# Performance work log

Hardware: AMD Instinct MI355X
Metric: run time of the kernel (lower is better)

## Reference

```python
"""Hybrid bidirectional encoder layer with parallel head groups (2-D neighbourhood attention heads + bidirectional order-2 Hyena long-convolution channel groups), post-LayerNorm with DeepNorm residual scaling, and a gated ConvFFN channel mixer. The same weights are applied to two request batches.

Inputs:  x_prompt (BATCH, SEQ, D_MODEL), x_sample (DEC_BATCH, DEC_SEQ, D_MODEL), per-layer weights stacked on a leading DEPTH axis.
Outputs: (y_prompt (BATCH, SEQ, D_MODEL), y_sample (DEC_BATCH, DEC_SEQ, D_MODEL)).
"""
import math
import jax, jax.numpy as jnp
from jax import lax
import numpy as np

D_MODEL = 1024
BATCH = 16
SEQ = 2048
DEPTH = 1
DEC_BATCH = 4
DEC_SEQ = 4096

GRID_W = 64
MIX_WIDTH = D_MODEL
ATTN_WIDTH = D_MODEL // 2
HYENA_WIDTH = MIX_WIDTH - ATTN_WIDTH
HEAD_DIM = 64
N_ATTN_HEADS = ATTN_WIDTH // HEAD_DIM
NA_ROWS_MAX = 8
NA_COLS = 16
HYENA_ORDER = 2
N_FILTERS = HYENA_ORDER - 1
FILTER_EMB = 33
FILTER_HIDDEN = 64
FILTER_INNER = 2
DECAY_TARGET = 1e-2
FAST_DECAY_PCT = 0.3
SLOW_DECAY_PCT = 1.5
MAX_DECAY = math.log(DECAY_TARGET) / FAST_DECAY_PCT
MIN_DECAY = math.log(DECAY_TARGET) / SLOW_DECAY_PCT
SHORT_CONV = 3
D_FF = 2816
FFN_CONV = 3
ALPHA = (2 * DEPTH) ** 0.25
BETA = (8 * DEPTH) ** -0.25
LN_EPS = 1e-5
RMS_EPS = 1e-6


def _layer_norm(x, g, b):
    x32 = x.astype(jnp.float32)
    mu = jnp.mean(x32, -1, keepdims=True)
    var = jnp.mean(jnp.square(x32 - mu), -1, keepdims=True)
    y = (x32 - mu) * lax.rsqrt(var + LN_EPS)
    return (y * g.astype(jnp.float32) + b.astype(jnp.float32)).astype(x.dtype)


def _rms_norm(x, g):
    x32 = x.astype(jnp.float32)
    y = x32 * lax.rsqrt(jnp.mean(jnp.square(x32), -1, keepdims=True) + RMS_EPS)
    return (y * g.astype(jnp.float32)).astype(x.dtype)


def _dwconv3(u, w, b):
    up = jnp.pad(u, ((0, 0), (1, 1), (0, 0)))
    return up[:, :-2] * w[0] + up[:, 1:-1] * w[1] + up[:, 2:] * w[2] + b


def _neighbourhood_attention(q, k, v, rpb):
    bsz, seq_len, _ = q.shape
    rows = seq_len // GRID_W
    kr = min(NA_ROWS_MAX, rows)
    shp = (bsz, rows, GRID_W, N_ATTN_HEADS, HEAD_DIM)
    q = q.reshape(shp) * (HEAD_DIM ** -0.5)
    k = k.reshape(shp)
    v = v.reshape(shp)
    r = np.arange(rows)
    row_idx = np.clip(r - kr // 2, 0, rows - kr)[:, None] + np.arange(kr)[None, :]
    c = np.arange(GRID_W)
    col_start = np.clip(c - NA_COLS // 2, 0, GRID_W - NA_COLS)
    col_mask = (c[None, :] >= col_start[:, None]) & (c[None, :] < col_start[:, None] + NA_COLS)
    dr = (row_idx - r[:, None]) + (NA_ROWS_MAX - 1)
    dc = np.clip(c[None, :] - c[:, None], -(NA_COLS - 1), NA_COLS - 1) + (NA_COLS - 1)
    bias = rpb[:, dr[:, None, :, None], dc[None, :, None, :]]
    k_blk = jnp.take(k, row_idx, axis=1)
    v_blk = jnp.take(v, row_idx, axis=1)
    s = jnp.einsum("brqhd,brikhd->bhrqik", q, k_blk).astype(jnp.float32)
    s = jnp.where(col_mask[None, None, None, :, None, :], s + bias.astype(jnp.float32)[None], -jnp.inf)
    p = jax.nn.softmax(s.reshape(s.shape[:4] + (kr * GRID_W,)), axis=-1).reshape(s.shape)
    o = jnp.einsum("bhrqik,brikhd->brqhd", p.astype(v.dtype), v_blk)
    return o.reshape(bsz, seq_len, N_ATTN_HEADS * HEAD_DIM)


def _hyena_filter_spectrum(seq_len, w1, b1, freq, w_inner, b_inner, w3):
    f32 = jnp.float32
    w1, b1, freq, w_inner, b_inner, w3 = (a.astype(f32) for a in (w1, b1, freq, w_inner, b_inner, w3))
    t = jnp.linspace(0.0, 1.0, seq_len, dtype=f32)[:, None]
    bands = (FILTER_EMB - 1) // 2
    freqs = jnp.linspace(1e-4, bands - 1, bands, dtype=f32)
    ang = (2.0 * math.pi * jnp.arange(seq_len, dtype=f32) / seq_len)[:, None] * freqs[None, :]
    z = jnp.concatenate([t, jnp.cos(ang), -jnp.sin(ang)], axis=-1)
    h = jnp.sin(freq * (z @ w1 + b1))
    for i in range(FILTER_INNER):
        h = jnp.sin(freq * (h @ w_inner[i] + b_inner[i]))
    h = (h @ w3).reshape(seq_len, 2, N_FILTERS, HYENA_WIDTH)
    deltas = jnp.abs(jnp.linspace(MIN_DECAY, MAX_DECAY, HYENA_WIDTH, dtype=f32))
    decay = jnp.exp(-t * deltas[None, :])
    h = h * decay[:, None, None, :]
    h_fwd, h_bwd = h[:, 0], h[:, 1]
    kern = jnp.concatenate([h_fwd, jnp.zeros_like(h_fwd[:1]), h_bwd[:0:-1]], axis=0)
    return jnp.fft.rfft(kern, axis=0)


def _hyena_mixer(u3, short_w, short_b, w1, b1, freq, w_inner, b_inner, w3, fbias):
    seq_len = u3.shape[1]
    uc = _dwconv3(u3, short_w, short_b)
    gates = [uc[..., o * HYENA_WIDTH:(o + 1) * HYENA_WIDTH].astype(jnp.float32) for o in range(HYENA_ORDER)]
    z = uc[..., HYENA_ORDER * HYENA_WIDTH:].astype(jnp.float32)
    kf = _hyena_filter_spectrum(seq_len, w1, b1, freq, w_inner, b_inner, w3)
    fb = fbias.astype(jnp.float32)
    for o, gate in enumerate(reversed(gates[1:])):
        z = z * gate
        zf = jnp.fft.rfft(z, n=2 * seq_len, axis=1)
        z = jnp.fft.irfft(zf * kf[:, o][None], n=2 * seq_len, axis=1)[:, :seq_len] + z * fb[o]
    return (z * gates[0]).astype(u3.dtype)


def _encoder_layer(x, w_in, short_w, short_b, rpb, filt_w1, filt_b1, filt_freq, filt_w_inner,
                   filt_b_inner, filt_w3, filt_bias, g_attn, g_hyena, w_out, ln1_g, ln1_b,
                   ffn_w_in, ffn_conv_w, ffn_conv_b, ffn_w_out, ln2_g, ln2_b):
    proj = jnp.einsum("bld,de->ble", x, w_in)
    q = proj[..., :ATTN_WIDTH]
    k = proj[..., ATTN_WIDTH:2 * ATTN_WIDTH]
    v = proj[..., 2 * ATTN_WIDTH:3 * ATTN_WIDTH]
    attn = _neighbourhood_attention(q, k, v, rpb)
    hy = _hyena_mixer(proj[..., 3 * ATTN_WIDTH:], short_w, short_b, filt_w1, filt_b1, filt_freq,
                      filt_w_inner, filt_b_inner, filt_w3, filt_bias)
    merged = jnp.concatenate([_rms_norm(attn, g_attn), _rms_norm(hy, g_hyena)], axis=-1)
    x = _layer_norm(ALPHA * x + merged @ w_out, ln1_g, ln1_b)
    u = _dwconv3(x @ ffn_w_in, ffn_conv_w, ffn_conv_b)
    hid = u[..., :D_FF] * jax.nn.gelu(u[..., D_FF:], approximate=False)
    x = _layer_norm(ALPHA * x + hid @ ffn_w_out, ln2_g, ln2_b)
    return x


def _trunk(x, params):
    for layer in range(DEPTH):
        x = _encoder_layer(x, *[p[layer] for p in params])
    return x


def setup_inputs(seed: int = 0) -> dict:
    key = jax.random.key(seed)
    ks = jax.random.split(key, 26)
    f32 = jnp.float32

    def nrm(k, shape, scale):
        return jax.random.normal(k, shape, f32) * scale

    n_proj = 3 * ATTN_WIDTH + (HYENA_ORDER + 1) * HYENA_WIDTH
    n_hy = (HYENA_ORDER + 1) * HYENA_WIDTH
    return {
        "x_prompt": nrm(ks[0], (BATCH, SEQ, D_MODEL), 1.0),
        "x_sample": nrm(ks[1], (DEC_BATCH, DEC_SEQ, D_MODEL), 1.0),
        "w_in": nrm(ks[2], (DEPTH, D_MODEL, n_proj), D_MODEL ** -0.5),
        "short_w": nrm(ks[3], (DEPTH, SHORT_CONV, n_hy), SHORT_CONV ** -0.5),
        "short_b": nrm(ks[4], (DEPTH, n_hy), 0.02),
        "rpb": nrm(ks[5], (DEPTH, N_ATTN_HEADS, 2 * NA_ROWS_MAX - 1, 2 * NA_COLS - 1), 0.1),
        "filt_w1": nrm(ks[6], (DEPTH, FILTER_EMB, FILTER_HIDDEN), FILTER_EMB ** -0.5),
        "filt_b1": nrm(ks[7], (DEPTH, FILTER_HIDDEN), 0.1),
        "filt_freq": 1.0 + nrm(ks[8], (DEPTH, FILTER_HIDDEN), 0.05),
        "filt_w_inner": nrm(ks[9], (DEPTH, FILTER_INNER, FILTER_HIDDEN, FILTER_HIDDEN), FILTER_HIDDEN ** -0.5),
        "filt_b_inner": nrm(ks[10], (DEPTH, FILTER_INNER, FILTER_HIDDEN), 0.1),
        "filt_w3": nrm(ks[11], (DEPTH, FILTER_HIDDEN, 2 * N_FILTERS * HYENA_WIDTH), FILTER_HIDDEN ** -0.5),
        "filt_bias": nrm(ks[12], (DEPTH, N_FILTERS, HYENA_WIDTH), 1.0),
        "g_attn": 1.0 + nrm(ks[13], (DEPTH, ATTN_WIDTH), 0.02),
        "g_hyena": 1.0 + nrm(ks[14], (DEPTH, HYENA_WIDTH), 0.02),
        "w_out": nrm(ks[15], (DEPTH, MIX_WIDTH, D_MODEL), MIX_WIDTH ** -0.5 * BETA),
        "ln1_g": 1.0 + nrm(ks[16], (DEPTH, D_MODEL), 0.02),
        "ln1_b": nrm(ks[17], (DEPTH, D_MODEL), 0.02),
        "ffn_w_in": nrm(ks[18], (DEPTH, D_MODEL, 2 * D_FF), D_MODEL ** -0.5),
        "ffn_conv_w": nrm(ks[19], (DEPTH, FFN_CONV, 2 * D_FF), FFN_CONV ** -0.5),
        "ffn_conv_b": nrm(ks[20], (DEPTH, 2 * D_FF), 0.02),
        "ffn_w_out": nrm(ks[21], (DEPTH, D_FF, D_MODEL), D_FF ** -0.5 * BETA),
        "ln2_g": 1.0 + nrm(ks[22], (DEPTH, D_MODEL), 0.02),
        "ln2_b": nrm(ks[23], (DEPTH, D_MODEL), 0.02),
    }


def reference(x_prompt, x_sample, w_in, short_w, short_b, rpb, filt_w1, filt_b1, filt_freq,
              filt_w_inner, filt_b_inner, filt_w3, filt_bias, g_attn, g_hyena, w_out, ln1_g, ln1_b,
              ffn_w_in, ffn_conv_w, ffn_conv_b, ffn_w_out, ln2_g, ln2_b):
    params = (w_in, short_w, short_b, rpb, filt_w1, filt_b1, filt_freq, filt_w_inner, filt_b_inner,
              filt_w3, filt_bias, g_attn, g_hyena, w_out, ln1_g, ln1_b, ffn_w_in, ffn_conv_w,
              ffn_conv_b, ffn_w_out, ln2_g, ln2_b)
    y_prompt = _trunk(x_prompt, params)
    y_sample = _trunk(x_sample, params)
    return (y_prompt, y_sample)
```

## Files before the change

### kernel.hip

```cpp
#include <hip/hip_runtime.h>
#include <hip/hip_cooperative_groups.h>
#include <cstdio>
#include <cstdint>
namespace cg = cooperative_groups;
namespace pg8 {
#define PG8_LAS __attribute__((address_space(3)))
typedef unsigned short bf16_t;
typedef short bf16x8 __attribute__((ext_vector_type(8)));
typedef float f32x4 __attribute__((ext_vector_type(4)));
typedef unsigned u32x4 __attribute__((ext_vector_type(4)));
constexpr int BM = 256, BK = 64, HALF = 128, HTB = HALF * BK * 2  , STAGE_BYTES = 8 * HTB, NXCD = 8, WGM = 8;

__host__ __device__ __forceinline__ int lds_byte(int r, int c) { const int st = (r >> 4) * 2 + (c >> 5), rr = r & 15, cc = c & 31, ob = rr * 64 + cc * 2; return st * 1024 + (ob ^ (((ob >> 9) & 1) << 5)); }
__host__ __device__ __forceinline__ void stage_rc(int b, int& R, int& C) { const int st = b / 1024, sb = b % 1024, swz = sb ^ (((sb >> 9) & 1) << 5); R = (st >> 1) * 16 + swz / 64; C = (st & 1) * 32 + (swz % 64) / 2; }
__host__ __device__ __forceinline__ int perm32(int rho) { const int n = rho >> 4, i = rho & 15; return 8 * (i >> 2) + 4 * n + (i & 3); }

struct Unit { int pm, pn; };
struct Gemm { const bf16_t* A; const bf16_t* Bt; int M, N, K; };

struct StaticOrder {
    int nM, nN, nwg, G, c;
    __host__ __device__ void init(int M, int N, int G_, int c_) { nM = M / BM; nN = N / BM; nwg = nM * nN; G = G_; c = c_; }
    __host__ __device__ bool next(int i, Unit& u) const {
        const long L = (long)i * G + c; if (L >= nwg) return false;
// ... 283 lines not shown
            asm volatile("s_waitcnt vmcnt(0)" ::: "memory");
        }
    }
    __syncthreads();
}

struct Args { const float* in[24]; float* out; unsigned char* ws; int ph_lo, ph_hi, li, pad; };
enum { I_XP = 0, I_XS, I_WIN, I_SW, I_SB, I_RPB, I_FW1, I_FB1, I_FFREQ, I_FWI, I_FBI, I_FW3, I_FBIAS, I_GA, I_GH, I_WOUT, I_LN1G, I_LN1B, I_FFW1, I_FFCW, I_FFCB, I_FFW2, I_LN2G, I_LN2B };

__device__ __forceinline__ void p0_transpose_item(const float* W, int K, int N, bf16_t* WT, LAS float* scr, int item, int lane) {
    const int nblk = N / 32, kb = item / nblk, nb = item % nblk, k0 = 64 * kb, n0 = 32 * nb;
#pragma unroll 8
    for (int i = 0; i < 32; ++i) { const int kk = 2 * i + (lane >> 5); scr[kk * 33 + (lane & 31)] = W[(size_t)(k0 + kk) * N + n0 + (lane & 31)]; }
    LDS_WAIT();
    const int c = lane & 7;
#pragma unroll
    for (int j = 0; j < 4; ++j) { const int n = (lane >> 3) + 8 * j; const LAS float* s = scr + (8 * c) * 33 + n;
        u32x4 o; o.x = pk2(s[0 * 33], s[1 * 33]); o.y = pk2(s[2 * 33], s[3 * 33]); o.z = pk2(s[4 * 33], s[5 * 33]); o.w = pk2(s[6 * 33], s[7 * 33]);
        *(u32x4*)(WT + (size_t)(n0 + n) * K + k0 + 8 * c) = o; }
    LDS_WAIT();
}

template <int L>
__device__ __forceinline__ void filter_unit(const Args& A, bf16_t* Rg, LAS unsigned char* lds, int chunk, int tid) {
    constexpr int NP = 8;
    LAS float* Z = (LAS float*)lds;
    LAS float* H1 = Z + NP * 36;
    LAS float* H2 = H1 + NP * 65;
    const float* w1 = A.in[I_FW1]; const float* b1 = A.in[I_FB1]; const float* fq = A.in[I_FFREQ];
    const float* wi = A.in[I_FWI]; const float* bi = A.in[I_FBI]; const float* w3 = A.in[I_FW3];
    const int t0 = chunk * NP;
    if (tid < NP * 33) {
        const int p = tid / 33, f = tid % 33, t = t0 + p; float val;
        if (f == 0) val = (float)t / (float)(L - 1);
        else { const int k = (f - 1) & 15; const float fr = 1e-4f + (float)k * ((15.0f - 1e-4f) / 15.0f); const float tr = ((float)t / (float)L) * fr; val = (f <= 16) ? sin_turns(tr + 0.25f) : -sin_turns(tr); }
        Z[p * 36 + f] = val;
    }
    __syncthreads();
    const int p_ = tid >> 6, j_ = tid & 63; const float fqj = fq[j_];
    { float a = b1[j_];
#pragma unroll 3
      for (int f = 0; f < 33; ++f) a += Z[p_ * 36 + f] * w1[f * 64 + j_];
      H1[p_ * 65 + j_] = fast_sin(fqj * a); }
    __syncthreads();
    { float a = bi[j_];
#pragma unroll 8
      for (int f = 0; f < 64; ++f) a += H1[p_ * 65 + f] * wi[f * 64 + j_];
      H2[p_ * 65 + j_] = fast_sin(fqj * a); }
    __syncthreads();
    { float a = bi[64 + j_];
#pragma unroll 8
      for (int f = 0; f < 64; ++f) a += H2[p_ * 65 + f] * wi[4096 + f * 64 + j_];
      H1[p_ * 65 + j_] = fast_sin(fqj * a); }
    __syncthreads();
    const int c = tid;
    float af[NP], ab[NP];
#pragma unroll
    for (int p = 0; p < NP; ++p) { af[p] = 0.f; ab[p] = 0.f; }
#pragma unroll 4
    for (int k = 0; k < 64; ++k) { const float wf = w3[k * 1024 + c], wb = w3[k * 1024 + 512 + c];
#pragma unroll
        for (int p = 0; p < NP; ++p) { const float h = H1[p * 65 + k]; af[p] += h * wf; ab[p] += h * wb; } }
    const float MIN_DECAY = -3.0701134573253945f, MAX_DECAY = -15.350567286626973f;
    const float delta = fabsf(MIN_DECAY + (float)c * ((MAX_DECAY - MIN_DECAY) / 511.0f));
    bf16_t* c0 = Rg + (size_t)c * (4 * L); bf16_t* c1 = c0 + 2 * L;
#pragma unroll
    for (int p = 0; p < NP; ++p) { const int t = t0 + p; const float tl = (float)t / (float)(L - 1); const float dec = __expf(-tl * delta);
        const bf16_t hf = (bf16_t)(pk2(af[p] * dec, 0.f) & 0xffffu), hb = (bf16_t)(pk2(ab[p] * dec, 0.f) & 0xffffu);
        c0[L - t] = hf; c1[L - t - 1] = hf;
        if (t >= 1) { c0[L + t] = hb; c1[L + t - 1] = hb; } else { c0[0] = 0; c1[2 * L - 1] = 0; } }
    __syncthreads();
}

__device__ __forceinline__ void p0_prologue(const Args& A, LAS unsigned char* lds, int tid, int wave, int lane) {
    unsigned char* ws = A.ws;
    const int bx = blockIdx.x, G = gridDim.x;
    for (int u = bx; u < 768; u += G) { if (u < 256) filter_unit<L_P>(A, (bf16_t*)(ws + WS_FILT_P), lds, u, tid); else filter_unit<L_S>(A, (bf16_t*)(ws + WS_FILT_S), lds, u - 256, tid); }
    __syncthreads();
    LAS float* scr = (LAS float*)(lds + wave * 16384);
    const int gw = bx * 8 + wave, NGW = G * 8;
    constexpr int I1 = 16 * 96, I2 = 16 * 32, I3 = 16 * 176, I4 = 44 * 32;
    for (int it = gw; it < I1 + I2 + I3 + I4; it += NGW) {
        int r = it;
        if (r < I1) { p0_transpose_item(A.in[I_WIN], 1024, 3072, (bf16_t*)(ws + WS_WIN), scr, r, lane); continue; } r -= I1;
        if (r < I2) { p0_transpose_item(A.in[I_WOUT], 1024, 1024, (bf16_t*)(ws + WS_WOUT), scr, r, lane); continue; } r -= I2;
        if (r < I3) { p0_transpose_item(A.in[I_FFW1], 1024, 5632, (bf16_t*)(ws + WS_WF1), scr, r, lane); continue; } r -= I3;
        p0_transpose_item(A.in[I_FFW2], 2816, 1024, (bf16_t*)(ws + WS_WF2), scr, r, lane);
    }
    bf16_t* xb = (bf16_t*)(ws + WS_XB);
    for (int m = gw; m < T_TOK; m += NGW) {
        const float* xr = (m < TOK_P) ? (A.in[I_XP] + (size_t)m * DM) : (A.in[I_XS] + (size_t)(m - TOK_P) * DM);
        const f32x4* x4 = (const f32x4*)xr + lane; u32x2* o = (u32x2*)(xb + (size_t)m * DM) + lane;
#pragma unroll
        for (int j = 0; j < 4; ++j) { const f32x4 v = x4[64 * j]; u32x2 w; w.x = pk2(v.x, v.y); w.y = pk2(v.z, v.w); o[64 * j] = w; }
    }
}

__device__ __forceinline__ s16x4 tr_read(unsigned lds_addr) { s16x4 r; asm volatile("ds_read_b64_tr_b16 %0, %1\n\ts_waitcnt lgkmcnt(0)" : "=&v"(r) : "v"(lds_addr) : "memory"); return r; }

__device__ constexpr bool att_need(int QT, int kt, int i) { return QT == 0 ? (kt == 0 || i < 4) : (kt == 1 || i >= 12); }
template <int KT, int ST>
__device__ __forceinline__ void att_pv_step(const f32x16 (&s)[2], f32x16 (&o)[2], unsigned abase) {
    u32x4 w;
    w.x = pk2(s[KT][8 * ST + 0], s[KT][8 * ST + 1]); w.y = pk2(s[KT][8 * ST + 2], s[KT][8 * ST + 3]);
    w.z = pk2(s[KT][8 * ST + 4], s[KT][8 * ST + 5]); w.w = pk2(s[KT][8 * ST + 6], s[KT][8 * ST + 7]);
    const bf16x8 pf = __builtin_bit_cast(bf16x8, w);
    s16x4 l0, h0, l1, h1;
    constexpr int OFF = (32 * KT + 16 * ST) * 144;
    asm volatile("ds_read_b64_tr_b16 %0, %4 offset:%5\n\tds_read_b64_tr_b16 %1, %4 offset:%6\n\tds_read_b64_tr_b16 %2, %4 offset:%7\n\tds_read_b64_tr_b16 %3, %4 offset:%8\n\ts_waitcnt lgkmcnt(0)"
                 : "=&v"(l0), "=&v"(h0), "=&v"(l1), "=&v"(h1) : "v"(abase), "i"(OFF), "i"(OFF + 8 * 144), "i"(OFF + 64), "i"(OFF + 64 + 8 * 144) : "memory");
    const bf16x8 v0 = __builtin_shufflevector(l0, h0, 0, 1, 2, 3, 4, 5, 6, 7), v1 = __builtin_shufflevector(l1, h1, 0, 1, 2, 3, 4, 5, 6, 7);
    o[0] = MFMA32(v0, pf, o[0]); o[1] = MFMA32(v1, pf, o[1]);
}
template <int QT>
__device__ __forceinline__ void attn_pass(const bf16_t* proj, const LAS float* bl, LAS unsigned char* vl, int tok0, int seqbase, int r, int r0, int h, int lane, LAS unsigned char* odst, float& ssout) {
    const int rr = lane & 31, hh = lane >> 5;
    bf16x8 qf[4];
// ... 115 lines not shown
}

__device__ __forceinline__ void hyprep_unit(const bf16_t* proj, const float* sw, const float* sb, bf16_t* vT, bf16_t* x0T, LAS unsigned char* lds, int u, int tid) {
    const int tok0 = 64 * u; int L, s_tile, seqbase;
    if (u < 512) { L = 2048; s_tile = (u & 31) * 64; seqbase = (u >> 5) * 2048; } else { const int v = u - 512; L = 4096; s_tile = (v & 63) * 64; seqbase = TOK_P + (v >> 6) * 4096; }
    LAS unsigned* VL = (LAS unsigned*)lds;
    LAS unsigned* XL = VL + 512 * 33;
    const int tslot = tid >> 7, cgp = tid & 127, c = 4 * cgp;
    f32x4 w[3][3], bb[3];
#pragma unroll
    for (int st = 0; st < 3; ++st) {
#pragma unroll
        for (int k = 0; k < 3; ++k) w[st][k] = *(const f32x4*)(sw + k * 1536 + st * 512 + c);
        bb[st] = *(const f32x4*)(sb + st * 512 + c); }
#pragma unroll 1
    for (int half = 0; half < 2; ++half) {
        const int tb = 16 * tslot + 8 * half;
        const int sbeg = s_tile + tb;
        const bf16_t* pbase = proj + (size_t)(tok0 + tb) * NPROJ + 1536 + c;
        u32x2 raw[10][3];
#pragma unroll
        for (int rI = 0; rI < 10; ++rI) { const int sp = sbeg + rI - 1; const bool ok = (sp >= 0) && (sp < L);
#pragma unroll
            for (int st = 0; st < 3; ++st) { u32x2 t = {0u, 0u}; if (ok) t = *(const u32x2*)(pbase + (ptrdiff_t)(rI - 1) * NPROJ + st * 512); raw[rI][st] = t; } }
        f32x4 vprev, xprev;
#pragma unroll
        for (int i = 0; i < 8; ++i) {
            f32x4 uc[3];
#pragma unroll
            for (int st = 0; st < 3; ++st) {
                const f32x4 p0 = {bflo(raw[i][st].x), bfhi(raw[i][st].x), bflo(raw[i][st].y), bfhi(raw[i][st].y)};
                const f32x4 p1 = {bflo(raw[i + 1][st].x), bfhi(raw[i + 1][st].x), bflo(raw[i + 1][st].y), bfhi(raw[i + 1][st].y)};
                const f32x4 p2 = {bflo(raw[i + 2][st].x), bfhi(raw[i + 2][st].x), bflo(raw[i + 2][st].y), bfhi(raw[i + 2][st].y)};
                uc[st] = w[st][0] * p0 + w[st][1] * p1 + w[st][2] * p2 + bb[st]; }
            const f32x4 vv = uc[2] * uc[1];
            if (i & 1) { const int tp = (tb + i) >> 1;
#pragma unroll
                for (int e = 0; e < 4; ++e) { VL[(c + e) * 33 + tp] = pk2(vprev[e], vv[e]); XL[(c + e) * 33 + tp] = pk2(xprev[e], uc[0][e]); } }
            vprev = vv; xprev = uc[0];
        }
    }
    __syncthreads();
    const size_t obase = (size_t)512 * seqbase + s_tile;
    for (int it = tid; it < 2 * 512 * 8; it += 512) { const int arr = it >> 12, row = (it >> 3) & 511, ch = it & 7;
        const LAS unsigned* src = (arr ? XL : VL) + row * 33 + 4 * ch; u32x4 v; v.x = src[0]; v.y = src[1]; v.z = src[2]; v.w = src[3];
        *(u32x4*)((arr ? x0T : vT) + obase + (size_t)row * L + 8 * ch) = v; }
    __syncthreads();
}

template <int L, int B>
__device__ __forceinline__ void toeplitz_unit(const bf16_t* Rg, const bf16_t* vT, bf16_t* hyT, const bf16_t* x0T, const float* fbias, LAS unsigned char* lds, int c, size_t kind_base, int tid, int wave, int lane) {
    constexpr int NB = L / 64, T1PT = 32 / B, PAD = T1PT - 1, NTILES = NB / T1PT, NTW = NTILES / 8;
    constexpr int VROWS = (NB + 2 * PAD) * B, VBYTES = VROWS * 144;
    LAS unsigned char* Vl = lds;
    LAS unsigned* E = (LAS unsigned*)(lds + VBYTES);
    LAS unsigned* O = E + L + 16;
    const bf16_t* vch = vT + kind_base + (size_t)c * L;
    bf16_t* hch = hyT + kind_base + (size_t)c * L;
    const bf16_t* xch = x0T + kind_base + (size_t)c * L;
    for (int idx = tid; idx < NB * B * 8; idx += 512) { const int ch = idx & 7, row = idx >> 3, b = row % B, s1 = row / B;
        const u32x4 v = *(const u32x4*)(vch + (size_t)b * 512 * L + 64 * s1 + 8 * ch);
        *(LAS u32x4*)(Vl + ((s1 + PAD) * B + b) * 144 + 16 * ch) = v; }
    for (int idx = tid; idx < 2 * PAD * B * 9; idx += 512) { const int ch = idx % 9, row = idx / 9; const int rrow = row < PAD * B ? row : (NB * B + row);
        *(LAS u32x4*)(Vl + rrow * 144 + 16 * ch) = (u32x4){0u, 0u, 0u, 0u}; }
    { const u32x4* src = (const u32x4*)(Rg + (size_t)c * 4 * L);
      for (int idx = tid; idx < L / 2; idx += 512) { const int cp = idx / (L / 4), k = idx % (L / 4); const u32x4 v = src[idx]; *(LAS u32x4*)((cp ? O : E) + 4 * k) = v; } }
    __syncthreads();
    const int rr = lane & 31, hh = lane >> 5;
    const LAS unsigned* fb = ((rr & 1) ? O : E) + ((L + 8 * hh - rr - (rr & 1)) >> 1);
    f32x16 acc[NTW][2];
#pragma unroll
    for (int i = 0; i < NTW; ++i)
#pragma unroll
        for (int m = 0; m < 2; ++m)
#pragma unroll
            for (int k = 0; k < 16; ++k) acc[i][m][k] = 0.f;
    const int t1l = rr / B, bcol = rr % B;
    const int dlo = T1PT * wave - (NB - 1), dhi = T1PT * (wave + 8 * (NTW - 1)) + T1PT - 1;
    for (int d = dlo; d <= dhi; ++d) {
        bf16x8 F[6];
#pragma unroll
        for (int q = 0; q < 6; ++q) { const LAS unsigned* p = fb - 8 * (4 * d - 3 + q); u32x4 w; w.x = p[0]; w.y = p[1]; w.z = p[2]; w.w = p[3]; F[q] = __builtin_bit_cast(bf16x8, w); }
#pragma unroll
        for (int i = 0; i < NTW; ++i) { const int j = wave + 8 * i;
            if (d >= T1PT * j - (NB - 1) && d <= T1PT * j + T1PT - 1) {
                const LAS unsigned char* vb = Vl + ((T1PT * j + t1l - d + PAD) * B + bcol) * 144 + 16 * hh;
#pragma unroll
                for (int kt = 0; kt < 4; ++kt) { const bf16x8 bf = *(const LAS bf16x8*)(vb + 32 * kt);
#pragma unroll
                    for (int mt = 0; mt < 2; ++mt) acc[i][mt] = MFMA32(F[2 * mt - kt + 3], bf, acc[i][mt]); }
            } }
    }
    const float fbv = fbias[c];
#pragma unroll
    for (int i = 0; i < NTW; ++i) { const int j = wave + 8 * i, t1 = T1PT * j + t1l;
#pragma unroll
        for (int mt = 0; mt < 2; ++mt)
#pragma unroll
            for (int g = 0; g < 4; ++g) { const int t0 = 32 * mt + 8 * g + 4 * hh;
                const u32x2 vv = *(const LAS u32x2*)(Vl + ((t1 + PAD) * B + bcol) * 144 + 2 * t0);
                const size_t go = (size_t)bcol * 512 * L + 64 * t1 + t0;
                const u32x2 xv = *(const u32x2*)(xch + go);
                const float y0 = (acc[i][mt][4 * g + 0] + fbv * bflo(vv.x)) * bflo(xv.x), y1 = (acc[i][mt][4 * g + 1] + fbv * bfhi(vv.x)) * bfhi(xv.x);
                const float y2 = (acc[i][mt][4 * g + 2] + fbv * bflo(vv.y)) * bflo(xv.y), y3 = (acc[i][mt][4 * g + 3] + fbv * bfhi(vv.y)) * bfhi(xv.y);
                u32x2 w; w.x = pk2(y0, y1); w.y = pk2(y2, y3);
                *(u32x2*)(hch + go) = w; } }
    __syncthreads();
}

__device__ __forceinline__ void hynorm_unit(const bf16_t* hyT, const float* g_hy, bf16_t* merged, LAS unsigned char* lds, int u, int tid, int wave, int lane) {
    const int tok0 = 64 * u; int L, s_tile, seqbase;
    if (u < 512) { L = 2048; s_tile = (u & 31) * 64; seqbase = (u >> 5) * 2048; } else { const int v = u - 512; L = 4096; s_tile = (v & 63) * 64; seqbase = TOK_P + (v >> 6) * 4096; }
    LAS unsigned char* HL = lds;
    LAS float* ssq = (LAS float*)(lds + 512 * 144);
// ... 20 lines not shown
        *(u32x4*)(orow + 8 * k8) = w; }
    __syncthreads();
}

__device__ __forceinline__ void ln_rows(float* io, bf16_t* ob, const float* g, const float* b, int gw, int NGW, int lane) {
    f32x4 gv[4], bv[4];
#pragma unroll
    for (int j = 0; j < 4; ++j) { gv[j] = ((const f32x4*)g)[lane + 64 * j]; bv[j] = ((const f32x4*)b)[lane + 64 * j]; }
    for (int m = gw; m < T_TOK; m += NGW) {
        f32x4* xr = (f32x4*)(io + (size_t)m * DM) + lane;
        f32x4 v[4]; float s = 0.f;
#pragma unroll
        for (int j = 0; j < 4; ++j) { v[j] = xr[64 * j]; s += (v[j].x + v[j].y) + (v[j].z + v[j].w); }
        const float mean = wave_sum(s) * (1.f / DM); float s2 = 0.f;
#pragma unroll
        for (int j = 0; j < 4; ++j) { v[j] = v[j] - mean; s2 += (v[j].x * v[j].x + v[j].y * v[j].y) + (v[j].z * v[j].z + v[j].w * v[j].w); }
        const float rstd = 1.f / sqrtf(wave_sum(s2) * (1.f / DM) + LN_EPS_F);
#pragma unroll
        for (int j = 0; j < 4; ++j) { const f32x4 y = v[j] * rstd * gv[j] + bv[j]; xr[64 * j] = y;
            if (ob) { u32x2 w; w.x = pk2(y.x, y.y); w.y = pk2(y.z, y.w); ((u32x2*)(ob + (size_t)m * DM))[lane + 64 * j] = w; } }
    }
}

__device__ __forceinline__ void convgelu_chunk(const bf16_t* U, bf16_t* H, const float* cw, const float* cb, int L, int gtid, int nthreads) {
    constexpr int NG = DFF / 4, RUN = 16;
    const int nitems = (CHUNK / RUN) * NG;
    for (int it = gtid; it < nitems; it += nthreads) {
        const int g = it % NG, run = it / NG, c = 4 * g, t0 = run * RUN, s0 = t0 % L;
        f32x4 wa[3], wg[3];
#pragma unroll
        for (int k = 0; k < 3; ++k) { wa[k] = *(const f32x4*)(cw + k * NFF + c); wg[k] = *(const f32x4*)(cw + k * NFF + DFF + c); }
        const f32x4 ba = *(const f32x4*)(cb + c), bg = *(const f32x4*)(cb + DFF + c);
        const bf16_t* ua = U + (size_t)t0 * NFF + c; const bf16_t* ug = ua + DFF;
        f32x4 pa, pg, ca, cg_, na, ng;
        { u32x2 a = {0u, 0u}, b = {0u, 0u}; if (s0 > 0) { a = *(const u32x2*)(ua - NFF); b = *(const u32x2*)(ug - NFF); }
          pa = (f32x4){bflo(a.x), bfhi(a.x), bflo(a.y), bfhi(a.y)}; pg = (f32x4){bflo(b.x), bfhi(b.x), bflo(b.y), bfhi(b.y)};
          a = *(const u32x2*)(ua); b = *(const u32x2*)(ug);
          ca = (f32x4){bflo(a.x), bfhi(a.x), bflo(a.y), bfhi(a.y)}; cg_ = (f32x4){bflo(b.x), bfhi(b.x), bflo(b.y), bfhi(b.y)}; }
#pragma unroll 4
        for (int i = 0; i < RUN; ++i) {
            u32x2 a = {0u, 0u}, b = {0u, 0u}; if (s0 + i + 1 < L) { a = *(const u32x2*)(ua + (size_t)(i + 1) * NFF); b = *(const u32x2*)(ug + (size_t)(i + 1) * NFF); }
            na = (f32x4){bflo(a.x), bfhi(a.x), bflo(a.y), bfhi(a.y)}; ng = (f32x4){bflo(b.x), bfhi(b.x), bflo(b.y), bfhi(b.y)};
            const f32x4 va = wa[0] * pa + wa[1] * ca + wa[2] * na + ba, vg = wg[0] * pg + wg[1] * cg_ + wg[2] * ng + bg;
            const pg8::f32x2 g01 = pg8::gelu_pk((pg8::f32x2){vg[0], vg[1]}), g23 = pg8::gelu_pk((pg8::f32x2){vg[2], vg[3]});
            const f32x4 hv = va * (f32x4){g01.x, g01.y, g23.x, g23.y};
            u32x2 w; w.x = pk2(hv[0], hv[1]); w.y = pk2(hv[2], hv[3]);
            *(u32x2*)(H + (size_t)(t0 + i) * DFF + c) = w;
            pa = ca; pg = cg_; ca = na; cg_ = ng;
        }
    }
}

constexpr int NPHASE = 15;
__global__ void __launch_bounds__(512) fwd_kernel(Args A) {
    extern __shared__ __attribute__((aligned(16))) unsigned char lds_raw[];
    LAS unsigned char* lds = (LAS unsigned char*)lds_raw;
    cg::grid_group grid = cg::this_grid();
    const int tid = threadIdx.x, lane = tid & 63, wave = __builtin_amdgcn_readfirstlane(tid >> 6);
    const int bx = blockIdx.x, G = gridDim.x;
    unsigned char* ws = A.ws;
    bf16_t* xb = (bf16_t*)(ws + WS_XB); bf16_t* merged = xb;
    bf16_t* proj = (bf16_t*)(ws + WS_PROJ);
    bf16_t* vT = (bf16_t*)A.out; bf16_t* x0T = vT + (size_t)T_TOK * HYW; bf16_t* hyT = x0T + (size_t)T_TOK * HYW;
    bf16_t* x1b = (bf16_t*)(ws + WS_X1B); bf16_t* ubuf = (bf16_t*)(ws + WS_U); bf16_t* hbuf = (bf16_t*)(ws + WS_HID);
    const int lo = A.ph_lo, hi = A.ph_hi;
    volatile LAS unsigned* bst = (volatile LAS unsigned*)(lds + LDS_BYTES - 64);
    if (tid < 16) bst[tid] = 0u;
    __syncthreads();
    XcdBarrier xbar = xcd_barrier_post((unsigned*)ws + A.li * XCD_BAR_WORDS, bst);
#ifndef PHASE_MASK
// ... 7 lines not shown
#ifndef CG_SEAMS
#define CG_SEAMS 1
#endif
#define SEAM(k) do { if (IN(k) && IN((k) + 1)) { if ((k) < CG_SEAMS) grid.sync(); else xcd_barrier(xbar); } } while (0)
#ifdef EXTRA_SYNCS
    for (int i_ = 0; i_ < EXTRA_SYNCS; ++i_) grid.sync();
#endif
    if (IN(0)) REPS(0) { p0_prologue(A, lds, tid, wave, lane); }
    SEAM(0);
    if (IN(1)) REPS(1) { pg8::Gemm g{xb, (const bf16_t*)(ws + WS_WIN), T_TOK, NPROJ, DM}; pg8::StaticOrder S; S.init(T_TOK, NPROJ, G, bx);
        pg8::EpiBf16<0> E{proj, NPROJ, nullptr, 0, 0, 1.f};
        pg8::gemm_phase<pg8::EpiBf16<0>, pg8::StaticOrder, true, true>(lds, g, S, E); }
    SEAM(1);
    if (IN(2)) {
#ifndef ATT_REPS
#define ATT_REPS 1
#endif
        for (int rep_ = 0; rep_ < ATT_REPS; ++rep_) { if (G == 256) { for (int i = 0; i < 3; ++i) attn_unit(proj, A.in[I_RPB], A.in[I_GA], merged, lds, 96 * (bx & 7) + (bx >> 3) + 32 * i, wave, lane); }
            else { for (int u = bx; u < 768; u += G) attn_unit(proj, A.in[I_RPB], A.in[I_GA], merged, lds, u, wave, lane); } }
        REPS(20) for (int u = bx; u < 768; u += G) hyprep_unit(proj, A.in[I_SW], A.in[I_SB], vT, x0T, lds, u, tid);
    }
    SEAM(2);
    if (IN(3)) {
        REPS(3) for (int u = bx; u < 1024; u += G) {
            if (u < 512) toeplitz_unit<L_P, 16>((const bf16_t*)(ws + WS_FILT_P), vT, hyT, x0T, A.in[I_FBIAS], lds, u, 0, tid, wave, lane);
            else toeplitz_unit<L_S, 4>((const bf16_t*)(ws + WS_FILT_S), vT, hyT, x0T, A.in[I_FBIAS], lds, u - 512, (size_t)512 * TOK_P, tid, wave, lane);
        }
    }
    SEAM(3);
    if (IN(4)) REPS(4) { for (int u = bx; u < 768; u += G) hynorm_unit(hyT, A.in[I_GH], merged, lds, u, tid, wave, lane); }
    SEAM(4);
    if (IN(5)) REPS(5) {
        { pg8::Gemm g{merged, (const bf16_t*)(ws + WS_WOUT), TOK_P, DM, DM}; pg8::StaticOrder S; S.init(TOK_P, DM, G, bx);
          pg8::EpiAxpyF32 E{A.in[I_XP], A.out, DM, ALPHA_F};
          pg8::gemm_phase<pg8::EpiAxpyF32, pg8::StaticOrder, true, true>(lds, g, S, E); }
        { pg8::Gemm g{merged + (size_t)TOK_P * DM, (const bf16_t*)(ws + WS_WOUT), T_TOK - TOK_P, DM, DM}; pg8::StaticOrder S; S.init(T_TOK - TOK_P, DM, G, bx);
          pg8::EpiAxpyF32 E{A.in[I_XS], A.out + (size_t)TOK_P * DM, DM, ALPHA_F};
          pg8::gemm_phase<pg8::EpiAxpyF32, pg8::StaticOrder, true, true>(lds, g, S, E); }
    }
    SEAM(5);
    if (IN(6)) ln_rows(A.out, x1b, A.in[I_LN1G], A.in[I_LN1B], bx * 8 + wave, G * 8, lane);
    SEAM(6);
#pragma unroll
    for (int k = 0; k < NCHUNK + 1; ++k) {
        const int ph = 7 + 2 * k;
        if (IN(ph)) {
            if (k >= 1) { pg8::Gemm g{hbuf, (const bf16_t*)(ws + WS_WF2), CHUNK, DM, DFF}; pg8::StaticOrder S; S.init(CHUNK, DM, G, bx);
                float* o = A.out + (size_t)(k - 1) * CHUNK * DM; pg8::EpiAxpyF32 E{o, o, DM, ALPHA_F};
                pg8::gemm_phase<pg8::EpiAxpyF32, pg8::StaticOrder, true, true>(lds, g, S, E); }
            if (k < NCHUNK) REPS(7 + 100 * k) { pg8::Gemm g{x1b + (size_t)k * CHUNK * DM, (const bf16_t*)(ws + WS_WF1), CHUNK, NFF, DM}; pg8::StaticOrder S; S.init(CHUNK, NFF, G, bx);
                pg8::EpiBf16<0> E{ubuf, NFF, nullptr, 0, 0, 1.f};
                pg8::gemm_phase<pg8::EpiBf16<0>, pg8::StaticOrder, true, true>(lds, g, S, E); }
        }
        SEAM(ph);
        if (k < NCHUNK) {
            if (IN(ph + 1)) REPS(8 + 100 * k) convgelu_chunk(ubuf, hbuf, A.in[I_FFCW], A.in[I_FFCB], k < 2 ? L_P : L_S, bx * 512 + tid, G * 512);
            SEAM(ph + 1);
        }
    }
    if (IN(14)) ln_rows(A.out, nullptr, A.in[I_LN2G], A.in[I_LN2B], bx * 8 + wave, G * 8, lane);
#undef IN
#undef SEAM
}

#ifndef MK_PER_PHASE
#define MK_PER_PHASE 0
#endif
extern "C" void kernel_launch(void* const* d_in, const int* in_sizes, int n_in, void* d_out, int out_size, void* d_ws, size_t ws_size, hipStream_t stream) {
    static int grid = 0;
    if (grid == 0) {
        if (n_in != 24 || out_size != T_TOK * DM || ws_size < WS_NEED) { fprintf(stderr, "kernel_launch: unexpected shapes n_in %d out %d ws %zu\n", n_in, out_size, ws_size); grid = -1; return; }
        int dev = 0, cus = 0, per_cu = 0;
        hipGetDevice(&dev); hipDeviceGetAttribute(&cus, hipDeviceAttributeMultiprocessorCount, dev);
        if (hipFuncSetAttribute((const void*)fwd_kernel, hipFuncAttributeMaxDynamicSharedMemorySize, LDS_BYTES) != hipSuccess) { fprintf(stderr, "hipFuncSetAttribute failed\n"); grid = -1; return; }
        if (hipOccupancyMaxActiveBlocksPerMultiprocessor(&per_cu, (const void*)fwd_kernel, 512, LDS_BYTES) != hipSuccess || per_cu < 1) { fprintf(stderr, "occupancy query: %d\n", per_cu); per_cu = 1; }
        (void)hipGetLastError();
        grid = cus * 1;
        fprintf(stderr, "kernel_launch: grid %d (cus %d, per_cu %d) ws %zu\n", grid, cus, per_cu, ws_size);
    }
// ... 21 lines not shown
```

Baseline: 2.418 ms.

## Batch filter MLP per 32 positions, halve filter storage, prefetch Toeplitz operands, widen convgelu

The Hyena filter generator now handles 32 positions per unit (five accumulators per thread) and writes a single reversed filter copy per channel with vector stores. The odd-shifted copy is rebuilt in LDS inside the Toeplitz unit instead of being stored in global memory. The Toeplitz inner loop now keeps filter fragments in registers as a sliding window and double-buffers the V operand loads. The conv-GELU pass processes 8 channels per thread with 128-bit loads, and the input cast handles two rows per iteration with branchless boundary loads. Together these cut redundant global traffic, filter-generation passes and LDS-load latency, at the cost of higher register pressure and an extra LDS pass plus barrier in the Toeplitz setup.

```diff
diff --git a/kernel.hip b/kernel.hip
--- a/kernel.hip
+++ b/kernel.hip
@@ -329,65 +329,79 @@
 }
 
 template <int L>
-__device__ __forceinline__ void filter_unit(const Args& A, bf16_t* Rg, LAS unsigned char* lds, int chunk, int tid) {
-    constexpr int NP = 8;
+__device__ __forceinline__ void filter_unit(const Args& A, bf16_t* Rg, LAS unsigned char* lds, int unit, int tid) {
+    constexpr int NP = 33;
     LAS float* Z = (LAS float*)lds;
     LAS float* H1 = Z + NP * 36;
     LAS float* H2 = H1 + NP * 65;
     const float* w1 = A.in[I_FW1]; const float* b1 = A.in[I_FB1]; const float* fq = A.in[I_FFREQ];
     const float* wi = A.in[I_FWI]; const float* bi = A.in[I_FBI]; const float* w3 = A.in[I_FW3];
-    const int t0 = chunk * NP;
-    if (tid < NP * 33) {
-        const int p = tid / 33, f = tid % 33, t = t0 + p; float val;
+    const int t0 = unit * 32;
+    for (int idx = tid; idx < NP * 33; idx += 512) {
+        const int p = idx / 33, f = idx % 33, t = min(t0 + p, L - 1); float val;
         if (f == 0) val = (float)t / (float)(L - 1);
         else { const int k = (f - 1) & 15; const float fr = 1e-4f + (float)k * ((15.0f - 1e-4f) / 15.0f); const float tr = ((float)t / (float)L) * fr; val = (f <= 16) ? sin_turns(tr + 0.25f) : -sin_turns(tr); }
         Z[p * 36 + f] = val;
     }
     __syncthreads();
-    const int p_ = tid >> 6, j_ = tid & 63; const float fqj = fq[j_];
-    { float a = b1[j_];
-#pragma unroll 3
-      for (int f = 0; f < 33; ++f) a += Z[p_ * 36 + f] * w1[f * 64 + j_];
-      H1[p_ * 65 + j_] = fast_sin(fqj * a); }
-    __syncthreads();
-    { float a = bi[j_];
-#pragma unroll 8
-      for (int f = 0; f < 64; ++f) a += H1[p_ * 65 + f] * wi[f * 64 + j_];
-      H2[p_ * 65 + j_] = fast_sin(fqj * a); }
-    __syncthreads();
-    { float a = bi[64 + j_];
-#pragma unroll 8
-      for (int f = 0; f < 64; ++f) a += H2[p_ * 65 + f] * wi[4096 + f * 64 + j_];
-      H1[p_ * 65 + j_] = fast_sin(fqj * a); }
+    const int pg = tid >> 6, j_ = tid & 63; const float fqj = fq[j_];
+    { float a0 = b1[j_], a1 = a0, a2 = a0, a3 = a0, a4 = a0;
+#pragma unroll 11
+      for (int f = 0; f < 33; ++f) { const float w = w1[f * 64 + j_]; a0 += Z[pg * 36 + f] * w; a1 += Z[(pg + 8) * 36 + f] * w; a2 += Z[(pg + 16) * 36 + f] * w; a3 += Z[(pg + 24) * 36 + f] * w; a4 += Z[32 * 36 + f] * w; }
+      H1[pg * 65 + j_] = fast_sin(fqj * a0); H1[(pg + 8) * 65 + j_] = fast_sin(fqj * a1); H1[(pg + 16) * 65 + j_] = fast_sin(fqj * a2); H1[(pg + 24) * 65 + j_] = fast_sin(fqj * a3); if (pg == 0) H1[32 * 65 + j_] = fast_sin(fqj * a4); }
+    __syncthreads();
+    { float a0 = bi[j_], a1 = a0, a2 = a0, a3 = a0, a4 = a0;
+#pragma unroll 16
+      for (int f = 0; f < 64; ++f) { const float w = wi[f * 64 + j_]; a0 += H1[pg * 65 + f] * w; a1 += H1[(pg + 8) * 65 + f] * w; a2 += H1[(pg + 16) * 65 + f] * w; a3 += H1[(pg + 24) * 65 + f] * w; a4 += H1[32 * 65 + f] * w; }
+      H2[pg * 65 + j_] = fast_sin(fqj * a0); H2[(pg + 8) * 65 + j_] = fast_sin(fqj * a1); H2[(pg + 16) * 65 + j_] = fast_sin(fqj * a2); H2[(pg + 24) * 65 + j_] = fast_sin(fqj * a3); if (pg == 0) H2[32 * 65 + j_] = fast_sin(fqj * a4); }
+    __syncthreads();
+    { float a0 = bi[64 + j_], a1 = a0, a2 = a0, a3 = a0, a4 = a0;
+#pragma unroll 16
+      for (int f = 0; f < 64; ++f) { const float w = wi[4096 + f * 64 + j_]; a0 += H2[pg * 65 + f] * w; a1 += H2[(pg + 8) * 65 + f] * w; a2 += H2[(pg + 16) * 65 + f] * w; a3 += H2[(pg + 24) * 65 + f] * w; a4 += H2[32 * 65 + f] * w; }
+      H1[pg * 65 + j_] = fast_sin(fqj * a0); H1[(pg + 8) * 65 + j_] = fast_sin(fqj * a1); H1[(pg + 16) * 65 + j_] = fast_sin(fqj * a2); H1[(pg + 24) * 65 + j_] = fast_sin(fqj * a3); if (pg == 0) H1[32 * 65 + j_] = fast_sin(fqj * a4); }
     __syncthreads();
     const int c = tid;
-    float af[NP], ab[NP];
-#pragma unroll
-    for (int p = 0; p < NP; ++p) { af[p] = 0.f; ab[p] = 0.f; }
+    float af[NP], ab[32];
+#pragma unroll
+    for (int p = 0; p < NP; ++p) af[p] = 0.f;
+#pragma unroll
+    for (int p = 0; p < 32; ++p) ab[p] = 0.f;
 #pragma unroll 4
     for (int k = 0; k < 64; ++k) { const float wf = w3[k * 1024 + c], wb = w3[k * 1024 + 512 + c];
 #pragma unroll
-        for (int p = 0; p < NP; ++p) { const float h = H1[p * 65 + k]; af[p] += h * wf; ab[p] += h * wb; } }
+        for (int p = 0; p < NP; ++p) { const float h = H1[p * 65 + k]; af[p] += h * wf; if (p < 32) ab[p] += h * wb; } }
     const float MIN_DECAY = -3.0701134573253945f, MAX_DECAY = -15.350567286626973f;
     const float delta = fabsf(MIN_DECAY + (float)c * ((MAX_DECAY - MIN_DECAY) / 511.0f));
-    bf16_t* c0 = Rg + (size_t)c * (4 * L); bf16_t* c1 = c0 + 2 * L;
-#pragma unroll
-    for (int p = 0; p < NP; ++p) { const int t = t0 + p; const float tl = (float)t / (float)(L - 1); const float dec = __expf(-tl * delta);
-        const bf16_t hf = (bf16_t)(pk2(af[p] * dec, 0.f) & 0xffffu), hb = (bf16_t)(pk2(ab[p] * dec, 0.f) & 0xffffu);
-        c0[L - t] = hf; c1[L - t - 1] = hf;
-        if (t >= 1) { c0[L + t] = hb; c1[L + t - 1] = hb; } else { c0[0] = 0; c1[2 * L - 1] = 0; } }
+#pragma unroll
+    for (int p = 0; p < NP; ++p) { const float tl = (float)(t0 + p) / (float)(L - 1); const float dec = __expf(-tl * delta); af[p] *= dec; if (p < 32) ab[p] *= dec; }
+    if (t0 == 0) ab[0] = af[0];
+    if (t0 + 32 == L) af[32] = 0.f;
+    bf16_t* R = Rg + (size_t)c * (2 * L);
+#pragma unroll
+    for (int q = 0; q < 4; ++q) { u32x4 w;
+        w.x = pk2(af[32 - 8 * q], af[31 - 8 * q]); w.y = pk2(af[30 - 8 * q], af[29 - 8 * q]); w.z = pk2(af[28 - 8 * q], af[27 - 8 * q]); w.w = pk2(af[26 - 8 * q], af[25 - 8 * q]);
+        *(u32x4*)(R + L - t0 - 32 + 8 * q) = w;
+        u32x4 v; v.x = pk2(ab[8 * q], ab[8 * q + 1]); v.y = pk2(ab[8 * q + 2], ab[8 * q + 3]); v.z = pk2(ab[8 * q + 4], ab[8 * q + 5]); v.w = pk2(ab[8 * q + 6], ab[8 * q + 7]);
+        *(u32x4*)(R + L + t0 + 8 * q) = v; }
     __syncthreads();
 }
 
 __device__ __forceinline__ void p0_prologue(const Args& A, LAS unsigned char* lds, int tid, int wave, int lane) {
     unsigned char* ws = A.ws;
     const int bx = blockIdx.x, G = gridDim.x;
-    for (int u = bx; u < 768; u += G) { if (u < 256) filter_unit<L_P>(A, (bf16_t*)(ws + WS_FILT_P), lds, u, tid); else filter_unit<L_S>(A, (bf16_t*)(ws + WS_FILT_S), lds, u - 256, tid); }
+#ifndef F_REPS
+#define F_REPS 1
+#define W_REPS 1
+#define X_REPS 1
+#define T_REPS 1
+#define CG_REPS 1
+#endif
+    for (int rep_ = 0; rep_ < F_REPS; ++rep_) for (int u = bx; u < 192; u += G) { if (u < 64) filter_unit<L_P>(A, (bf16_t*)(ws + WS_FILT_P), lds, u, tid); else filter_unit<L_S>(A, (bf16_t*)(ws + WS_FILT_S), lds, u - 64, tid); }
     __syncthreads();
     LAS float* scr = (LAS float*)(lds + wave * 16384);
     const int gw = bx * 8 + wave, NGW = G * 8;
     constexpr int I1 = 16 * 96, I2 = 16 * 32, I3 = 16 * 176, I4 = 44 * 32;
-    for (int it = gw; it < I1 + I2 + I3 + I4; it += NGW) {
+    for (int rep_ = 0; rep_ < W_REPS; ++rep_) for (int it = gw; it < I1 + I2 + I3 + I4; it += NGW) {
         int r = it;
         if (r < I1) { p0_transpose_item(A.in[I_WIN], 1024, 3072, (bf16_t*)(ws + WS_WIN), scr, r, lane); continue; } r -= I1;
         if (r < I2) { p0_transpose_item(A.in[I_WOUT], 1024, 1024, (bf16_t*)(ws + WS_WOUT), scr, r, lane); continue; } r -= I2;
@@ -395,11 +409,18 @@
         p0_transpose_item(A.in[I_FFW2], 2816, 1024, (bf16_t*)(ws + WS_WF2), scr, r, lane);
     }
     bf16_t* xb = (bf16_t*)(ws + WS_XB);
-    for (int m = gw; m < T_TOK; m += NGW) {
+    for (int rep_ = 0; rep_ < X_REPS; ++rep_) for (int m = gw; m < T_TOK; m += 2 * NGW) {
+        const int m2 = m + NGW;
         const float* xr = (m < TOK_P) ? (A.in[I_XP] + (size_t)m * DM) : (A.in[I_XS] + (size_t)(m - TOK_P) * DM);
+        const float* xr2 = (m2 < TOK_P) ? (A.in[I_XP] + (size_t)m2 * DM) : (A.in[I_XS] + (size_t)(m2 - TOK_P) * DM);
         const f32x4* x4 = (const f32x4*)xr + lane; u32x2* o = (u32x2*)(xb + (size_t)m * DM) + lane;
-#pragma unroll
-        for (int j = 0; j < 4; ++j) { const f32x4 v = x4[64 * j]; u32x2 w; w.x = pk2(v.x, v.y); w.y = pk2(v.z, v.w); o[64 * j] = w; }
+        const f32x4* y4 = (const f32x4*)xr2 + lane; u32x2* o2 = (u32x2*)(xb + (size_t)m2 * DM) + lane;
+        f32x4 v[4], v2[4];
+#pragma unroll
+        for (int j = 0; j < 4; ++j) { v[j] = x4[64 * j]; v2[j] = (m2 < T_TOK) ? y4[64 * j] : v[j]; }
+#pragma unroll
+        for (int j = 0; j < 4; ++j) { u32x2 w; w.x = pk2(v[j].x, v[j].y); w.y = pk2(v[j].z, v[j].w); o[64 * j] = w;
+            if (m2 < T_TOK) { u32x2 w2; w2.x = pk2(v2[j].x, v2[j].y); w2.y = pk2(v2[j].z, v2[j].w); o2[64 * j] = w2; } }
     }
 }
 
@@ -561,7 +582,7 @@
 #pragma unroll
         for (int rI = 0; rI < 10; ++rI) { const int sp = sbeg + rI - 1; const bool ok = (sp >= 0) && (sp < L);
 #pragma unroll
-            for (int st = 0; st < 3; ++st) { u32x2 t = {0u, 0u}; if (ok) t = *(const u32x2*)(pbase + (ptrdiff_t)(rI - 1) * NPROJ + st * 512); raw[rI][st] = t; } }
+            for (int st = 0; st < 3; ++st) { u32x2 t = *(const u32x2*)(pbase + (ptrdiff_t)(ok ? rI - 1 : 0) * NPROJ + st * 512); if (!ok) t = (u32x2){0u, 0u}; raw[rI][st] = t; } }
         f32x4 vprev, xprev;
 #pragma unroll
         for (int i = 0; i < 8; ++i) {
@@ -602,8 +623,10 @@
         *(LAS u32x4*)(Vl + ((s1 + PAD) * B + b) * 144 + 16 * ch) = v; }
     for (int idx = tid; idx < 2 * PAD * B * 9; idx += 512) { const int ch = idx % 9, row = idx / 9; const int rrow = row < PAD * B ? row : (NB * B + row);
         *(LAS u32x4*)(Vl + rrow * 144 + 16 * ch) = (u32x4){0u, 0u, 0u, 0u}; }
-    { const u32x4* src = (const u32x4*)(Rg + (size_t)c * 4 * L);
-      for (int idx = tid; idx < L / 2; idx += 512) { const int cp = idx / (L / 4), k = idx % (L / 4); const u32x4 v = src[idx]; *(LAS u32x4*)((cp ? O : E) + 4 * k) = v; } }
+    { const u32x4* src = (const u32x4*)(Rg + (size_t)c * 2 * L);
+      for (int idx = tid; idx < L / 4; idx += 512) { const u32x4 v = src[idx]; *(LAS u32x4*)(E + 4 * idx) = v; } }
+    __syncthreads();
+    for (int e = tid; e < L; e += 512) { const unsigned lo = E[e], hi = (e + 1 < L) ? E[e + 1] : 0u; O[e] = (lo >> 16) | (hi << 16); }
     __syncthreads();
     const int rr = lane & 31, hh = lane >> 5;
     const LAS unsigned* fb = ((rr & 1) ? O : E) + ((L + 8 * hh - rr - (rr & 1)) >> 1);
@@ -616,19 +639,38 @@
             for (int k = 0; k < 16; ++k) acc[i][m][k] = 0.f;
     const int t1l = rr / B, bcol = rr % B;
     const int dlo = T1PT * wave - (NB - 1), dhi = T1PT * (wave + 8 * (NTW - 1)) + T1PT - 1;
+    bf16x8 F[6];
+#pragma unroll
+    for (int q = 0; q < 6; ++q) { const LAS unsigned* p = fb - 8 * (4 * dlo - 3 + q); u32x4 w; w.x = p[0]; w.y = p[1]; w.z = p[2]; w.w = p[3]; F[q] = __builtin_bit_cast(bf16x8, w); }
+    int vrow[NTW];
+#pragma unroll
+    for (int i = 0; i < NTW; ++i) vrow[i] = T1PT * (wave + 8 * i) + t1l + PAD;
+    bf16x8 Bc[NTW][4];
+#pragma unroll
+    for (int i = 0; i < NTW; ++i) { const LAS unsigned char* vb = Vl + (max(vrow[i] - dlo, 0) * B + bcol) * 144 + 16 * hh;
+#pragma unroll
+        for (int kt = 0; kt < 4; ++kt) Bc[i][kt] = *(const LAS bf16x8*)(vb + 32 * kt); }
     for (int d = dlo; d <= dhi; ++d) {
-        bf16x8 F[6];
-#pragma unroll
-        for (int q = 0; q < 6; ++q) { const LAS unsigned* p = fb - 8 * (4 * d - 3 + q); u32x4 w; w.x = p[0]; w.y = p[1]; w.z = p[2]; w.w = p[3]; F[q] = __builtin_bit_cast(bf16x8, w); }
+        bf16x8 Fn[4], Bn[NTW][4];
+#pragma unroll
+        for (int q = 0; q < 4; ++q) { const LAS unsigned* p = fb - 8 * (4 * d + 3 + q); u32x4 w; w.x = p[0]; w.y = p[1]; w.z = p[2]; w.w = p[3]; Fn[q] = __builtin_bit_cast(bf16x8, w); }
+#pragma unroll
+        for (int i = 0; i < NTW; ++i) { const LAS unsigned char* vb = Vl + (max(vrow[i] - d - 1, 0) * B + bcol) * 144 + 16 * hh;
+#pragma unroll
+            for (int kt = 0; kt < 4; ++kt) Bn[i][kt] = *(const LAS bf16x8*)(vb + 32 * kt); }
 #pragma unroll
         for (int i = 0; i < NTW; ++i) { const int j = wave + 8 * i;
             if (d >= T1PT * j - (NB - 1) && d <= T1PT * j + T1PT - 1) {
-                const LAS unsigned char* vb = Vl + ((T1PT * j + t1l - d + PAD) * B + bcol) * 144 + 16 * hh;
-#pragma unroll
-                for (int kt = 0; kt < 4; ++kt) { const bf16x8 bf = *(const LAS bf16x8*)(vb + 32 * kt);
-#pragma unroll
-                    for (int mt = 0; mt < 2; ++mt) acc[i][mt] = MFMA32(F[2 * mt - kt + 3], bf, acc[i][mt]); }
+#pragma unroll
+                for (int kt = 0; kt < 4; ++kt)
+#pragma unroll
+                    for (int mt = 0; mt < 2; ++mt) acc[i][mt] = MFMA32(F[2 * mt - kt + 3], Bc[i][kt], acc[i][mt]);
             } }
+        F[0] = F[4]; F[1] = F[5]; F[2] = Fn[0]; F[3] = Fn[1]; F[4] = Fn[2]; F[5] = Fn[3];
+#pragma unroll
+        for (int i = 0; i < NTW; ++i)
+#pragma unroll
+            for (int kt = 0; kt < 4; ++kt) Bc[i][kt] = Bn[i][kt];
     }
     const float fbv = fbias[c];
 #pragma unroll
@@ -695,30 +737,31 @@
     }
 }
 
+struct V8 { f32x4 a, b; };
+__device__ __forceinline__ V8 unpack8(u32x4 r) { V8 o; o.a = (f32x4){bflo(r.x), bfhi(r.x), bflo(r.y), bfhi(r.y)}; o.b = (f32x4){bflo(r.z), bfhi(r.z), bflo(r.w), bfhi(r.w)}; return o; }
 __device__ __forceinline__ void convgelu_chunk(const bf16_t* U, bf16_t* H, const float* cw, const float* cb, int L, int gtid, int nthreads) {
-    constexpr int NG = DFF / 4, RUN = 16;
+    constexpr int NG = DFF / 8, RUN = 16;
     const int nitems = (CHUNK / RUN) * NG;
     for (int it = gtid; it < nitems; it += nthreads) {
-        const int g = it % NG, run = it / NG, c = 4 * g, t0 = run * RUN, s0 = t0 % L;
-        f32x4 wa[3], wg[3];
-#pragma unroll
-        for (int k = 0; k < 3; ++k) { wa[k] = *(const f32x4*)(cw + k * NFF + c); wg[k] = *(const f32x4*)(cw + k * NFF + DFF + c); }
-        const f32x4 ba = *(const f32x4*)(cb + c), bg = *(const f32x4*)(cb + DFF + c);
+        const int g = it % NG, run = it / NG, c = 8 * g, t0 = run * RUN, s0 = t0 % L;
+        V8 wa[3], wg[3], ba, bg;
+#pragma unroll
+        for (int k = 0; k < 3; ++k) { wa[k].a = *(const f32x4*)(cw + k * NFF + c); wa[k].b = *(const f32x4*)(cw + k * NFF + c + 4); wg[k].a = *(const f32x4*)(cw + k * NFF + DFF + c); wg[k].b = *(const f32x4*)(cw + k * NFF + DFF + c + 4); }
+        ba.a = *(const f32x4*)(cb + c); ba.b = *(const f32x4*)(cb + c + 4); bg.a = *(const f32x4*)(cb + DFF + c); bg.b = *(const f32x4*)(cb + DFF + c + 4);
         const bf16_t* ua = U + (size_t)t0 * NFF + c; const bf16_t* ug = ua + DFF;
-        f32x4 pa, pg, ca, cg_, na, ng;
-        { u32x2 a = {0u, 0u}, b = {0u, 0u}; if (s0 > 0) { a = *(const u32x2*)(ua - NFF); b = *(const u32x2*)(ug - NFF); }
-          pa = (f32x4){bflo(a.x), bfhi(a.x), bflo(a.y), bfhi(a.y)}; pg = (f32x4){bflo(b.x), bfhi(b.x), bflo(b.y), bfhi(b.y)};
-          a = *(const u32x2*)(ua); b = *(const u32x2*)(ug);
-          ca = (f32x4){bflo(a.x), bfhi(a.x), bflo(a.y), bfhi(a.y)}; cg_ = (f32x4){bflo(b.x), bfhi(b.x), bflo(b.y), bfhi(b.y)}; }
+        const u32x4 z4 = {0u, 0u, 0u, 0u};
+        V8 pa, pg, ca, cg_;
+        { const bool okp = s0 > 0; const ptrdiff_t rp = okp ? -(ptrdiff_t)NFF : 0; u32x4 a = *(const u32x4*)(ua + rp), b = *(const u32x4*)(ug + rp); if (!okp) { a = z4; b = z4; }
+          pa = unpack8(a); pg = unpack8(b); ca = unpack8(*(const u32x4*)(ua)); cg_ = unpack8(*(const u32x4*)(ug)); }
 #pragma unroll 4
         for (int i = 0; i < RUN; ++i) {
-            u32x2 a = {0u, 0u}, b = {0u, 0u}; if (s0 + i + 1 < L) { a = *(const u32x2*)(ua + (size_t)(i + 1) * NFF); b = *(const u32x2*)(ug + (size_t)(i + 1) * NFF); }
-            na = (f32x4){bflo(a.x), bfhi(a.x), bflo(a.y), bfhi(a.y)}; ng = (f32x4){bflo(b.x), bfhi(b.x), bflo(b.y), bfhi(b.y)};
-            const f32x4 va = wa[0] * pa + wa[1] * ca + wa[2] * na + ba, vg = wg[0] * pg + wg[1] * cg_ + wg[2] * ng + bg;
-            const pg8::f32x2 g01 = pg8::gelu_pk((pg8::f32x2){vg[0], vg[1]}), g23 = pg8::gelu_pk((pg8::f32x2){vg[2], vg[3]});
-            const f32x4 hv = va * (f32x4){g01.x, g01.y, g23.x, g23.y};
-            u32x2 w; w.x = pk2(hv[0], hv[1]); w.y = pk2(hv[2], hv[3]);
-            *(u32x2*)(H + (size_t)(t0 + i) * DFF + c) = w;
+            const bool okn = s0 + i + 1 < L; const size_t rn = (size_t)(okn ? i + 1 : i) * NFF; u32x4 a = *(const u32x4*)(ua + rn), b = *(const u32x4*)(ug + rn); if (!okn) { a = z4; b = z4; }
+            const V8 na = unpack8(a), ng = unpack8(b);
+            const f32x4 va0 = wa[0].a * pa.a + wa[1].a * ca.a + wa[2].a * na.a + ba.a, va1 = wa[0].b * pa.b + wa[1].b * ca.b + wa[2].b * na.b + ba.b;
+            const f32x4 vg0 = wg[0].a * pg.a + wg[1].a * cg_.a + wg[2].a * ng.a + bg.a, vg1 = wg[0].b * pg.b + wg[1].b * cg_.b + wg[2].b * ng.b + bg.b;
+            const pg8::f32x2 g0 = pg8::gelu_pk((pg8::f32x2){vg0[0], vg0[1]}), g1 = pg8::gelu_pk((pg8::f32x2){vg0[2], vg0[3]}), g2 = pg8::gelu_pk((pg8::f32x2){vg1[0], vg1[1]}), g3 = pg8::gelu_pk((pg8::f32x2){vg1[2], vg1[3]});
+            u32x4 w; w.x = pk2(va0[0] * g0.x, va0[1] * g0.y); w.y = pk2(va0[2] * g1.x, va0[3] * g1.y); w.z = pk2(va1[0] * g2.x, va1[1] * g2.y); w.w = pk2(va1[2] * g3.x, va1[3] * g3.y);
+            *(u32x4*)(H + (size_t)(t0 + i) * DFF + c) = w;
             pa = ca; pg = cg_; ca = na; cg_ = ng;
         }
     }
@@ -772,7 +815,7 @@
     }
     SEAM(2);
     if (IN(3)) {
-        REPS(3) for (int u = bx; u < 1024; u += G) {
+        for (int rep_ = 0; rep_ < T_REPS; ++rep_) for (int u = bx; u < 1024; u += G) {
             if (u < 512) toeplitz_unit<L_P, 16>((const bf16_t*)(ws + WS_FILT_P), vT, hyT, x0T, A.in[I_FBIAS], lds, u, 0, tid, wave, lane);
             else toeplitz_unit<L_S, 4>((const bf16_t*)(ws + WS_FILT_S), vT, hyT, x0T, A.in[I_FBIAS], lds, u - 512, (size_t)512 * TOK_P, tid, wave, lane);
         }
@@ -804,7 +847,7 @@
         }
         SEAM(ph);
         if (k < NCHUNK) {
-            if (IN(ph + 1)) REPS(8 + 100 * k) convgelu_chunk(ubuf, hbuf, A.in[I_FFCW], A.in[I_FFCB], k < 2 ? L_P : L_S, bx * 512 + tid, G * 512);
+            if (IN(ph + 1)) for (int rep_ = 0; rep_ < (k == 0 ? CG_REPS : 1); ++rep_) convgelu_chunk(ubuf, hbuf, A.in[I_FFCW], A.in[I_FFCB], k < 2 ? L_P : L_S, bx * 512 + tid, G * 512);
             SEAM(ph + 1);
         }
     }
```

Result: faster. 2.223 ms (-8.0%).
